# Performance work log

Measured on AMD Instinct MI355X. Metric: run time of the kernel, lower is better.

Reference implementation:

```python
"""Two interleaved hybrid decoder layers (causal).

Layer i uses token mixer (i mod 2): 0 -> forgetting attention (FoX), 1 -> LongNet-style
mixture of dilated sliding-window attentions with a shared T5 relative-position bias.
Every layer is a macaron: x += 1/2 SwiGLU(RMSNorm x); x += mixer(RMSNorm x);
x += cross-attention(RMSNorm x, memory); x += 1/2 SwiGLU(RMSNorm x). One final RMSNorm.

Inputs:  x   (BATCH, SEQ, D_MODEL) float32
         mem (BATCH, N_MEM, D_MODEL) float32
         learned parameters (see setup_inputs)
Output:  (BATCH, SEQ, D_MODEL)
"""
import jax, jax.numpy as jnp
from jax import lax
import numpy as np

D_MODEL = 2048
BATCH = 8
SEQ = 2048
DEPTH = 2

N_MEM = 256
HEAD_DIM = 128
FOX_HEADS = 16
DIL_PATTERNS = ((128, 1), (512, 4), (2048, 16))
DIL_GROUP_HEADS = 6
DIL_HEADS = DIL_GROUP_HEADS * len(DIL_PATTERNS)
CROSS_HEADS = 4
D_FF = 5632
NUM_BUCKETS = 32
MAX_DISTANCE = 2048
Q_BLOCK = 128
N_MIXERS = 2
N_FOX_LAYERS = (DEPTH + 1) // 2
N_DIL_LAYERS = DEPTH // 2
RMS_EPS = 1e-6
NEG_INF = -1e30


def rmsnorm(x, g):
    xf = x.astype(jnp.float32)
    y = xf * lax.rsqrt(jnp.mean(xf * xf, axis=-1, keepdims=True) + RMS_EPS)
    return (y * g.astype(jnp.float32)).astype(x.dtype)


def swiglu(h, w_in, w_out):
    gu = h @ w_in
    gate, up = gu[..., :D_FF], gu[..., D_FF:]
    return (jax.nn.silu(gate) * up) @ w_out


def t5_bucket(dist):
    """Causal T5 bucket of non-negative distances (static numpy ints)."""
    max_exact = NUM_BUCKETS // 2
    d = np.maximum(dist, 1).astype(np.float32)
    large = max_exact + (np.log(d / max_exact) / np.log(MAX_DISTANCE / max_exact)
                         * (NUM_BUCKETS - max_exact)).astype(np.int32)
    large = np.minimum(large, NUM_BUCKETS - 1)
    return np.where(dist < max_exact, dist, large).astype(np.int32)


def fox_mixer(h, w_in, b_f, w_out):
    """Forgetting attention: logit[t,s] += c_t - c_s, c = cumsum(log sigmoid forget gate)."""
    B, S, _ = h.shape
    HD = FOX_HEADS * HEAD_DIM
    proj = h @ w_in
    q = proj[..., :HD].reshape(B, S, FOX_HEADS, HEAD_DIM)
    k = proj[..., HD:2 * HD].reshape(B, S, FOX_HEADS, HEAD_DIM)
    v = proj[..., 2 * HD:3 * HD].reshape(B, S, FOX_HEADS, HEAD_DIM)
    logf = jax.nn.log_sigmoid((proj[..., 3 * HD:] + b_f).astype(jnp.float32))
    c = jnp.cumsum(logf, axis=1).transpose(0, 2, 1)
    scale = HEAD_DIM ** -0.5
    pos = jnp.arange(S)

    def one_block(i):
        start = i * Q_BLOCK
        qb = lax.dynamic_slice_in_dim(q, start, Q_BLOCK, axis=1)
        cq = lax.dynamic_slice_in_dim(c, start, Q_BLOCK, axis=2)
        t = start + jnp.arange(Q_BLOCK)
        logits = (jnp.einsum('bqhd,bshd->bhqs', qb, k).astype(jnp.float32) * scale
                  + cq[..., None] - c[:, :, None, :])
        causal = pos[None, :] <= t[:, None]
        logits = jnp.where(causal[None, None], logits, NEG_INF)
        p = jax.nn.softmax(logits, axis=-1).astype(v.dtype)
        return jnp.einsum('bhqs,bshd->bqhd', p, v)

    o = lax.map(one_block, jnp.arange(S // Q_BLOCK))
    o = o.transpose(1, 0, 2, 3, 4).reshape(B, S, HD)
    return o @ w_out


def dilated_group_attention(q, k, v, bias_gk, dil, n_keys):
    """q,k,v: (B,S,G,dh); keys at t, t-d, t-2d, ... gathered by stride. Returns out, lse."""
    B, S, G, dh = q.shape
    offs = jnp.asarray(np.arange(n_keys) * dil, jnp.int32)
    scale = dh ** -0.5

    def one_block(i):
        start = i * Q_BLOCK
        t = start + jnp.arange(Q_BLOCK)
        idx = t[:, None] - offs[None, :]
        valid = idx >= 0
        idx = jnp.maximum(idx, 0)
        qb = lax.dynamic_slice_in_dim(q, start, Q_BLOCK, axis=1)
        kb = k[:, idx]
        vb = v[:, idx]
        logits = (jnp.einsum('bqgd,bqkgd->bgqk', qb, kb).astype(jnp.float32) * scale
                  + bias_gk[None, :, None, :])
        logits = jnp.where(valid[None, None], logits, NEG_INF)
        m = jnp.max(logits, axis=-1, keepdims=True)
        e = jnp.exp(logits - m)
        den = jnp.sum(e, axis=-1, keepdims=True)
        p = (e / den).astype(v.dtype)
        out = jnp.einsum('bgqk,bqkgd->bqgd', p, vb)
        lse = (m + jnp.log(den))[..., 0].transpose(0, 2, 1)
        return out, lse

    o, lse = lax.map(one_block, jnp.arange(S // Q_BLOCK))
    o = o.transpose(1, 0, 2, 3, 4).reshape(B, S, G, dh)
    lse = lse.transpose(1, 0, 2, 3).reshape(B, S, G)
    return o, lse


def dilated_mixer(h, w_in, w_out, rel_bias):
    """Mixture of dilated causal windows; groups combined by softmax-denominator weights."""
    B, S, _ = h.shape
    n_g = len(DIL_PATTERNS)
    HD = DIL_HEADS * HEAD_DIM
    proj = h @ w_in
    q = proj[..., :HD].reshape(B, S, n_g, DIL_GROUP_HEADS, HEAD_DIM)
    k = proj[..., HD:2 * HD].reshape(B, S, n_g, DIL_GROUP_HEADS, HEAD_DIM)
    v = proj[..., 2 * HD:].reshape(B, S, n_g, DIL_GROUP_HEADS, HEAD_DIM)
    outs, lses = [], []
    for g, (window, dil) in enumerate(DIL_PATTERNS):
        n_keys = window // dil + 1
        buckets = t5_bucket(np.arange(n_keys) * dil)
        bias = rel_bias[buckets][:, g * DIL_GROUP_HEADS:(g + 1) * DIL_GROUP_HEADS]
        bias = bias.T.astype(jnp.float32)
        o, lse = dilated_group_attention(q[:, :, g], k[:, :, g], v[:, :, g], bias, dil, n_keys)
        outs.append(o)
        lses.append(lse)
    o = jnp.stack(outs, axis=2)
    alpha = jax.nn.softmax(jnp.stack(lses, axis=2), axis=2)
    mixed = (o * alpha[..., None].astype(o.dtype)).reshape(B, S, HD)
    return mixed @ w_out


def memory_cross_attention(h, mem_n, w_q, w_kv, w_out):
    B, S, _ = h.shape
    M = mem_n.shape[1]
    q = (h @ w_q).reshape(B, S, CROSS_HEADS, HEAD_DIM)
    kv = (mem_n @ w_kv).reshape(B, M, 2, CROSS_HEADS, HEAD_DIM)
    logits = jnp.einsum('bshd,bmhd->bhsm', q, kv[:, :, 0]).astype(jnp.float32) * HEAD_DIM ** -0.5
    p = jax.nn.softmax(logits, axis=-1).astype(kv.dtype)
    o = jnp.einsum('bhsm,bmhd->bshd', p, kv[:, :, 1]).reshape(B, S, CROSS_HEADS * HEAD_DIM)
    return o @ w_out


def setup_inputs(seed: int = 0) -> dict:
    key = jax.random.key(seed)
    ks = jax.random.split(key, 24)
    f32 = jnp.float32

    def nrm(k, shape, scale):
        return jax.random.normal(k, shape, f32) * scale

    def gain(k, shape):
        return 1.0 + 0.02 * jax.random.normal(k, shape, f32)

    D = D_MODEL
    fox_hd = FOX_HEADS * HEAD_DIM
    dil_hd = DIL_HEADS * HEAD_DIM
    cr_hd = CROSS_HEADS * HEAD_DIM
    return {
        "x": jax.random.normal(ks[0], (BATCH, SEQ, D), f32),
        "mem": jax.random.normal(ks[1], (BATCH, N_MEM, D), f32),
        "ffn1_norm": gain(ks[2], (DEPTH, D)),
        "ffn1_w_in": nrm(ks[3], (DEPTH, D, 2 * D_FF), D ** -0.5),
        "ffn1_w_out": nrm(ks[4], (DEPTH, D_FF, D), D_FF ** -0.5),
        "mix_norm": gain(ks[5], (DEPTH, D)),
        "fox_w_in": nrm(ks[6], (N_FOX_LAYERS, D, 3 * fox_hd + FOX_HEADS), D ** -0.5),
        "fox_b_f": 3.0 + 0.5 * jax.random.normal(ks[7], (N_FOX_LAYERS, FOX_HEADS), f32),
        "fox_w_out": nrm(ks[8], (N_FOX_LAYERS, fox_hd, D), fox_hd ** -0.5),
        "dil_w_in": nrm(ks[9], (N_DIL_LAYERS, D, 3 * dil_hd), D ** -0.5),
        "dil_w_out": nrm(ks[10], (N_DIL_LAYERS, dil_hd, D), dil_hd ** -0.5),
        "rel_bias": nrm(ks[11], (NUM_BUCKETS, DIL_HEADS), 0.3),
        "cross_norm": gain(ks[12], (DEPTH, D)),
        "mem_norm": gain(ks[13], (D,)),
        "cross_w_q": nrm(ks[14], (DEPTH, D, cr_hd), D ** -0.5),
        "cross_w_kv": nrm(ks[15], (DEPTH, D, 2 * cr_hd), D ** -0.5),
        "cross_w_out": nrm(ks[16], (DEPTH, cr_hd, D), cr_hd ** -0.5),
        "ffn2_norm": gain(ks[17], (DEPTH, D)),
        "ffn2_w_in": nrm(ks[18], (DEPTH, D, 2 * D_FF), D ** -0.5),
        "ffn2_w_out": nrm(ks[19], (DEPTH, D_FF, D), D_FF ** -0.5),
        "final_norm": gain(ks[20], (D,)),
    }


def reference(x, mem, ffn1_norm, ffn1_w_in, ffn1_w_out, mix_norm, fox_w_in, fox_b_f,
              fox_w_out, dil_w_in, dil_w_out, rel_bias, cross_norm, mem_norm, cross_w_q,
              cross_w_kv, cross_w_out, ffn2_norm, ffn2_w_in, ffn2_w_out, final_norm):
    mem_n = rmsnorm(mem, mem_norm)
    for i in range(DEPTH):
        x = x + 0.5 * swiglu(rmsnorm(x, ffn1_norm[i]), ffn1_w_in[i], ffn1_w_out[i])
        h = rmsnorm(x, mix_norm[i])
        j = i // N_MIXERS
        if i % N_MIXERS == 0:
            x = x + fox_mixer(h, fox_w_in[j], fox_b_f[j], fox_w_out[j])
        else:
            x = x + dilated_mixer(h, dil_w_in[j], dil_w_out[j], rel_bias)
        x = x + memory_cross_attention(rmsnorm(x, cross_norm[i]), mem_n,
                                       cross_w_q[i], cross_w_kv[i], cross_w_out[i])
        x = x + 0.5 * swiglu(rmsnorm(x, ffn2_norm[i]), ffn2_w_in[i], ffn2_w_out[i])
    return rmsnorm(x, final_norm)
```

## Files before the change

kernel.hip:

```cpp
#include <hip/hip_runtime.h>
#include <hip/hip_cooperative_groups.h>
#include <cstdio>
#include <cstdint>
namespace cg = cooperative_groups;

#define LAS __attribute__((address_space(3)))
#define GAS __attribute__((address_space(1)))
typedef unsigned short bf16_t;
typedef short bf16x8 __attribute__((ext_vector_type(8)));
typedef float f32x4 __attribute__((ext_vector_type(4)));
typedef float f32x16 __attribute__((ext_vector_type(16)));
typedef unsigned u32x4 __attribute__((ext_vector_type(4)));
typedef unsigned u32x2 __attribute__((ext_vector_type(2)));

constexpr int BATCH = 8, SEQ = 2048, DM = 2048, TOK = BATCH * SEQ, NMEM = 256, TMEM = BATCH * NMEM;
constexpr int FOXH = 16, DILH = 18, CRH = 4, DFF = 5632;
constexpr int FOX_N = 6160, FOX_QKV = 6144, DIL_N = 6912, DIL_HD = 2304, CR_HD = 512, CR_KV = 1024;
constexpr int ACT_LD = 6912, HB_LD = 2304;
constexpr float LOG2E = 1.4426950408889634f, LN2 = 0.6931471805599453f;
constexpr float QSCALE = 0.08838834764831845f * 1.4426950408889634f;
constexpr float RMS_EPS = 1e-6f;

constexpr size_t MiB = 1u << 20;
constexpr size_t SZ_FFN_IN = 44 * MiB, SZ_FFN_OUT = 22 * MiB;
// ... 68 lines not shown
            for (int m = 0; m < 4; ++m) rs[ai][m] = 1.0f;
        return;
    }
    if (tag != pm) {
        tag = pm;
#pragma unroll
        for (int ai = 0; ai < 2; ++ai)
#pragma unroll
            for (int m = 0; m < 4; ++m) {
                const float* pp = P + (size_t)(row0 + ai * HALF + m * 16) * 32 + fq * 8; const f32x4 a = *(const GAS f32x4*)pp, b = *(const GAS f32x4*)(pp + 4);
                float s = ((a.x + a.y) + (a.z + a.w)) + ((b.x + b.y) + (b.z + b.w)); s += __shfl_xor(s, 16); s += __shfl_xor(s, 32);
                rs[ai][m] = __builtin_amdgcn_rsqf(s * (1.0f / DM) + RMS_EPS);
                cache[(ai * 4 + m) * 64 + lane] = rs[ai][m];
            }
    } else {
#pragma unroll
        for (int ai = 0; ai < 2; ++ai)
#pragma unroll
            for (int m = 0; m < 4; ++m) rs[ai][m] = cache[(ai * 4 + m) * 64 + lane];
    }
}
struct EpiSwiglu {
    static constexpr bool PERM = true;
    bf16_t* O; const float* P;
    __device__ __forceinline__ void operator()(const f32x4 (&acc)[2][2][4][2], const Unit& u, int wr, int wc, int fr, int fq, LAS float* cache, int& tag) const {
        const int row0 = u.pm * BM + wr * 64 + fr, col0 = u.pn * 128 + wc * 32 + 8 * fq;
        float rs[2][4]; row_rstd(P, u.pm, row0, fq, fr + 16 * fq, cache, tag, rs);
#pragma unroll
        for (int ai = 0; ai < 2; ++ai)
#pragma unroll
            for (int m = 0; m < 4; ++m) {
                bf16_t* rowp = O + (size_t)(row0 + ai * HALF + m * 16) * ACT_LD + col0; const float r = rs[ai][m];
                const float nrl = -LOG2E * r, r2 = r * r;
                const f32x4 ga = acc[ai][0][m][0], gb = acc[ai][0][m][1];
                const f32x4 pa = (ga * acc[ai][1][m][0]) * r2, pb = (gb * acc[ai][1][m][1]) * r2;
                const f32x4 ta = ga * nrl, tb = gb * nrl;
                f32x4 da, db;
#pragma unroll
                for (int j = 0; j < 4; ++j) { da[j] = __builtin_amdgcn_exp2f(ta[j]); db[j] = __builtin_amdgcn_exp2f(tb[j]); }
                da = da + 1.0f; db = db + 1.0f;
#pragma unroll
                for (int j = 0; j < 4; ++j) { da[j] = __builtin_amdgcn_rcpf(da[j]); db[j] = __builtin_amdgcn_rcpf(db[j]); }
                const f32x4 oa = pa * da, ob = pb * db;
                u32x4 w; w.x = cvt_pk_bf16(oa[0], oa[1]); w.y = cvt_pk_bf16(oa[2], oa[3]); w.z = cvt_pk_bf16(ob[0], ob[1]); w.w = cvt_pk_bf16(ob[2], ob[3]);
                *(GAS u32x4*)rowp = w;
            }
    }
};
struct EpiResid {
    static constexpr bool PERM = true;
    const float* base32; bf16_t* xb; float* out32; float alpha; float* P;
    __device__ __forceinline__ void operator()(const f32x4 (&acc)[2][2][4][2], const Unit& u, int wr, int wc, int fr, int fq, LAS float* cache, int& tag) const {
        const int row0 = u.pm * BM + wr * 64 + fr, col0 = u.pn * BM + wc * 32 + 8 * fq;
        if (!base32) {
            u32x4 xv[2][4][2];
#pragma unroll
            for (int ai = 0; ai < 2; ++ai)
#pragma unroll
                for (int m = 0; m < 4; ++m)
#pragma unroll
                    for (int bj = 0; bj < 2; ++bj) xv[ai][m][bj] = *(const GAS u32x4*)(xb + (size_t)(row0 + ai * HALF + m * 16) * DM + col0 + bj * HALF);
            asm volatile("" ::: "memory");
#pragma unroll
            for (int ai = 0; ai < 2; ++ai)
#pragma unroll
                for (int m = 0; m < 4; ++m) {
                    const int row = row0 + ai * HALF + m * 16; const size_t off = (size_t)row * DM + col0; float ss = 0.f;
#pragma unroll
                    for (int bj = 0; bj < 2; ++bj) {
                        const u32x4 b = xv[ai][m][bj];
                        f32x4 x0 = (f32x4){bf_lo(b.x), bf_hi(b.x), bf_lo(b.y), bf_hi(b.y)}, x1 = (f32x4){bf_lo(b.z), bf_hi(b.z), bf_lo(b.w), bf_hi(b.w)};
                        x0 = x0 + acc[ai][bj][m][0] * alpha; x1 = x1 + acc[ai][bj][m][1] * alpha;
                        ss += ((x0.x * x0.x + x0.y * x0.y) + (x0.z * x0.z + x0.w * x0.w)) + ((x1.x * x1.x + x1.y * x1.y) + (x1.z * x1.z + x1.w * x1.w));
                        if (out32) { *(GAS f32x4*)(out32 + off + bj * HALF) = x0; *(GAS f32x4*)(out32 + off + bj * HALF + 4) = x1; }
                        else { u32x4 w; w.x = cvt_pk_bf16(x0.x, x0.y); w.y = cvt_pk_bf16(x0.z, x0.w); w.z = cvt_pk_bf16(x1.x, x1.y); w.w = cvt_pk_bf16(x1.z, x1.w); *(GAS u32x4*)(xb + off + bj * HALF) = w; }
                    }
                    ss += __shfl_xor(ss, 16); ss += __shfl_xor(ss, 32); if (fq == 0) ((GAS float*)P)[(size_t)row * 32 + u.pn * 4 + wc] = ss;
                }
            return;
        }
#pragma unroll
        for (int ai = 0; ai < 2; ++ai)
#pragma unroll
            for (int m = 0; m < 4; ++m) {
                const int row = row0 + ai * HALF + m * 16; const size_t off = (size_t)row * DM + col0; float ss = 0.f;
#pragma unroll
                for (int bj = 0; bj < 2; ++bj) {
                    f32x4 x0, x1;
                    if (base32) { x0 = *(const GAS f32x4*)(base32 + off + bj * HALF); x1 = *(const GAS f32x4*)(base32 + off + bj * HALF + 4); }
                    else { const u32x4 b = *(const GAS u32x4*)(xb + off + bj * HALF); x0 = (f32x4){bf_lo(b.x), bf_hi(b.x), bf_lo(b.y), bf_hi(b.y)}; x1 = (f32x4){bf_lo(b.z), bf_hi(b.z), bf_lo(b.w), bf_hi(b.w)}; }
                    x0 = x0 + acc[ai][bj][m][0] * alpha; x1 = x1 + acc[ai][bj][m][1] * alpha;
                    ss += ((x0.x * x0.x + x0.y * x0.y) + (x0.z * x0.z + x0.w * x0.w)) + ((x1.x * x1.x + x1.y * x1.y) + (x1.z * x1.z + x1.w * x1.w));
                    if (out32) { *(GAS f32x4*)(out32 + off + bj * HALF) = x0; *(GAS f32x4*)(out32 + off + bj * HALF + 4) = x1; }
                    else { u32x4 w; w.x = cvt_pk_bf16(x0.x, x0.y); w.y = cvt_pk_bf16(x0.z, x0.w); w.z = cvt_pk_bf16(x1.x, x1.y); w.w = cvt_pk_bf16(x1.z, x1.w); *(GAS u32x4*)(xb + off + bj * HALF) = w; }
                }
                ss += __shfl_xor(ss, 16); ss += __shfl_xor(ss, 32); if (fq == 0) ((GAS float*)P)[(size_t)row * 32 + u.pn * 4 + wc] = ss;
                if (m & 1) asm volatile("" ::: "memory");
            }
    }
};
struct EpiProj {
    static constexpr bool PERM = true;
    bf16_t* O0; int ld0; int nscale; float scale0; int gate_tile; float* gate; bf16_t* O1; int ld1; const float* P;
    __device__ __forceinline__ void operator()(const f32x4 (&acc)[2][2][4][2], const Unit& u, int wr, int wc, int fr, int fq, LAS float* cache, int& tag) const {
        const int row0 = u.pm * BM + wr * 64 + fr;
        float rs[2][4]; row_rstd(u.g ? nullptr : P, u.pm, row0, fq, fr + 16 * fq, cache, tag, rs);
        if (u.g == 0 && u.pn == gate_tile) {
            if (wc == 0 && fq < 2) {
#pragma unroll
                for (int ai = 0; ai < 2; ++ai)
#pragma unroll
                    for (int m = 0; m < 4; ++m) { float* gp = gate + (size_t)(row0 + ai * HALF + m * 16) * 16 + 8 * fq; *(GAS f32x4*)gp = acc[ai][0][m][0] * rs[ai][m]; *(GAS f32x4*)(gp + 4) = acc[ai][0][m][1] * rs[ai][m]; }
            }
            return;
        }
        bf16_t* base = u.g ? O1 : O0; const int ld = u.g ? ld1 : ld0; const float sc = (u.g == 0 && u.pn < nscale) ? scale0 : 1.0f;
        const int col0 = u.pn * BM + wc * 32 + 8 * fq;
#pragma unroll
        for (int ai = 0; ai < 2; ++ai)
#pragma unroll
            for (int m = 0; m < 4; ++m) {
                bf16_t* rowp = base + (size_t)(row0 + ai * HALF + m * 16) * ld + col0; const float r = sc * rs[ai][m];
#pragma unroll
                for (int bj = 0; bj < 2; ++bj) { const f32x4 v0 = acc[ai][bj][m][0] * r, v1 = acc[ai][bj][m][1] * r; u32x4 w; w.x = cvt_pk_bf16(v0[0], v0[1]); w.y = cvt_pk_bf16(v0[2], v0[3]); w.z = cvt_pk_bf16(v1[0], v1[1]); w.w = cvt_pk_bf16(v1[2], v1[3]);
                    *(GAS u32x4*)(rowp + bj * HALF) = w; }
            }
    }
};

template <class Epi>
__device__ __forceinline__ void gemm_phase(LAS unsigned char* lds, const GemmSet g, const Order& S, const Epi& E) {
    int tid = threadIdx.x; asm volatile("" : "+v"(tid));
    const int wid = __builtin_amdgcn_readfirstlane(tid >> 6), lane = tid & 63, wr = wid >> 2, wc = wid & 3, fr = lane & 15, fq = lane >> 4;
// ... 37 lines not shown
    PG8_STAGE(PG8_SB(0, 0), cB, voffB); PG8_STAGE(PG8_SB(0, 1), cB + hstep, voffB); PG8_STAGE(PG8_SA(0, 0), cA, voffA); PG8_STAGE(PG8_SA(0, 1), cA + hstepA, voffA);
    if (wr == 1) PG8_BAR;
    PG8_WAIT_V(2); PG8_BAR;
    PG8_STAGE(PG8_SB(1, 0), cB + kstep, voffB); PG8_STAGE(PG8_SA(1, 0), cA + kstep, voffA); PG8_STAGE(PG8_SB(1, 1), cB + hstep + kstep, voffB);
    PG8_WAIT_V(6); PG8_BAR;
    for (;;) {
        const bool has_next = S.next(ui + 1, nxt);
        const char* nA = has_next ? (const char*)(nxt.g ? g.A1 : g.A0) + (size_t)nxt.pm * tstepA : cA; const char* nB = has_next ? (const char*)(nxt.g ? g.B1 : g.B0) + (size_t)nxt.pn * tstep : cB;
        for (int t = 0; t < nt; t += 2) {
            const bool last = (t == nt - 2);
            const char* a1 = cA + (size_t)(t + 1) * kstep;
            const char* a2 = last ? nA : cA + (size_t)(t + 2) * kstep; const char* b2 = last ? nB : cB + (size_t)(t + 2) * kstep;
            const char* a3 = a2 + kstep; const char* b3 = b2 + kstep;
            PG8_LDB(B0, 0, 0); PG8_LDB(B1, 0, 1); PG8_SCHED; PG8_LDA(At, 0, 0); PG8_STAGE(PG8_SA(1, 1), a1 + hstepA, voffA);
            PG8_WAIT_V(8); PG8_WAIT_L(0); PG8_BAR; PG8_MMA(0, 0, At, B0); PG8_MMA(0, 1, At, B1); PG8_BAR; PG8_SCHED;
            PG8_LDA(At, 0, 1); PG8_STAGE(PG8_SB(0, 0), b2, voffB); PG8_STAGE(PG8_SB(0, 1), b2 + hstep, voffB); PG8_STAGE(PG8_SA(0, 0), a2, voffA);
            PG8_WAIT_V(8); PG8_WAIT_L(0); PG8_BAR; PG8_MMA(1, 0, At, B0); PG8_MMA(1, 1, At, B1); PG8_BAR; PG8_SCHED;
            PG8_LDB(B0, 1, 0); PG8_LDB(B1, 1, 1); PG8_SCHED; PG8_LDA(At, 1, 0); PG8_STAGE(PG8_SA(0, 1), a2 + hstepA, voffA);
            PG8_WAIT_V(8); PG8_WAIT_L(0); PG8_BAR; PG8_MMA(0, 0, At, B0); PG8_MMA(0, 1, At, B1); PG8_BAR; PG8_SCHED;
            PG8_LDA(At, 1, 1); PG8_STAGE(PG8_SB(1, 0), b3, voffB); PG8_STAGE(PG8_SB(1, 1), b3 + hstep, voffB); PG8_STAGE(PG8_SA(1, 0), a3, voffA);
            PG8_WAIT_V(8); PG8_WAIT_L(0); PG8_BAR; PG8_MMA(1, 0, At, B0); PG8_MMA(1, 1, At, B1); PG8_BAR; PG8_SCHED;
        }
        if (wr == 0) PG8_BAR;
        E(acc, cur, wr, wc, fr, fq, rcache, rtag);
        if (!has_next) break;
#pragma unroll
        for (int a = 0; a < 2; ++a)
#pragma unroll
            for (int b = 0; b < 2; ++b)
#pragma unroll
                for (int m = 0; m < 4; ++m)
#pragma unroll
                    for (int n = 0; n < 2; ++n) acc[a][b][m][n] = (f32x4){0.f, 0.f, 0.f, 0.f};
        cur = nxt; cA = nA; cB = nB; ++ui;
        if (wr == 1) PG8_BAR;
    }
    PG8_WAIT_V(0);
    PG8_BAR;
#undef PG8_SA
#undef PG8_SB
#undef PG8_STAGE
#undef PG8_LDA
#undef PG8_LDB
#undef PG8_MMA
#undef PG8_WAIT_V
#undef PG8_WAIT_L
#undef PG8_BAR
#undef PG8_SCHED
}
}

namespace att {
constexpr int KROW = 272, VROW = 144, KBUF = 64 * KROW, VBUF = 128 * VROW;
constexpr int OFF_K = 0, OFF_V = 2 * KBUF, OFF_BIAS = OFF_V + 2 * VBUF, OFF_RED = OFF_BIAS + 8192;
struct Args {
    const bf16_t* Q; const bf16_t* K; const bf16_t* V; bf16_t* O; float* lse;
    int q_pitch, kv_pitch, o_pitch, lse_pitch;
    int q_tok0, k_tok0, dil, logL;
    int q0, kt_lo, kt_hi;
    const float* aux; float bf;
};
__device__ __forceinline__ int crow(int r, int hi) { return (r & 3) + 8 * (r >> 2) + 4 * hi; }

template <int MODE>
__device__ __forceinline__ void unit(LAS unsigned char* lds, const Args& a) {
    int tid = threadIdx.x; asm volatile("" : "+v"(tid));
    const int lane = tid & 63, wid = __builtin_amdgcn_readfirstlane(tid >> 6), r32 = lane & 31, hi = lane >> 5;
    const int Lm1 = (1 << a.logL) - 1;
#define ATOK(base, p) ((base) + ((p) >> a.logL) + ((p) & Lm1) * a.dil)
    LAS float* bl = (LAS float*)(lds + OFF_BIAS);
    if (MODE == 1) {
        LAS float* red = (LAS float*)(lds + OFF_RED);
        const float* gz = a.aux + (size_t)a.k_tok0 * 16;
        float v[4];
#pragma unroll
        for (int e = 0; e < 4; ++e) { const float y = ((const GAS float*)gz)[(size_t)(4 * tid + e) * 16] + a.bf; v[e] = fminf(y, 0.f) - log1pf(expf(-fabsf(y))); }
        v[1] += v[0]; v[2] += v[1]; v[3] += v[2];
        const float tot = v[3]; float sc = tot;
#pragma unroll
        for (int o = 1; o < 64; o <<= 1) { const float n = __shfl_up(sc, o); if (lane >= o) sc += n; }
        if (lane == 63) red[wid] = sc;
        __syncthreads();
        float woff = 0.f;
        for (int w = 0; w < wid; ++w) woff += red[w];
        const float excl = woff + sc - tot;
#pragma unroll
        for (int e = 0; e < 4; ++e) bl[4 * tid + e] = -(excl + v[e]) * LOG2E;
    } else if (MODE == 2) {
        if (tid < 320) bl[tid] = -1e30f;
        __syncthreads();
        if (tid <= 128) {
            const int d = tid * a.dil; int bucket;
            if (d < 16) bucket = d;
            else {
                bucket = 16 + (d >= 22) + (d >= 30) + (d >= 40) + (d >= 54) + (d >= 73) + (d >= 99) + (d >= 134) + (d >= 182) + (d >= 246) + (d >= 332) + (d >= 450) + (d >= 609) + (d >= 825) + (d >= 1117) + (d >= 1513);
            }
            bl[96 + tid] = ((const GAS float*)a.aux)[bucket * DILH] * LOG2E;
        }
    }
    const int qlo = a.q0 + 32 * wid, qp = qlo + r32;
    const size_t qtok = (size_t)ATOK(a.q_tok0, qp);
    bf16x8 qf[8];
    { const bf16_t* qrow = a.Q + qtok * a.q_pitch + 8 * hi;
#pragma unroll
      for (int ks = 0; ks < 8; ++ks) qf[ks] = *(const GAS bf16x8*)(qrow + 16 * ks); }
    f32x16 o[4];
#pragma unroll
    for (int db = 0; db < 4; ++db)
#pragma unroll
        for (int r = 0; r < 16; ++r) o[db][r] = 0.f;
    float mrun = -1e29f, lrun = 0.f;
    u32x4 kreg[2], vreg[2];
#define LOAD_TILE(kt) do { _Pragma("unroll") for (int i_ = 0; i_ < 2; ++i_) { const int id_ = tid + 512 * i_; \
        { const int row_ = id_ >> 4, ch_ = id_ & 15, kp_ = 64 * (kt) + row_; kreg[i_] = *(const GAS u32x4*)(a.K + (size_t)ATOK(a.k_tok0, kp_) * a.kv_pitch + ch_ * 8); } \
        { const int kv_ = id_ & 63, ch_ = id_ >> 6, kp_ = 64 * (kt) + kv_; vreg[i_] = *(const GAS u32x4*)(a.V + (size_t)ATOK(a.k_tok0, kp_) * a.kv_pitch + ch_ * 8); } } } while (0)
#define STORE_TILE(buf) do { _Pragma("unroll") for (int i_ = 0; i_ < 2; ++i_) { const int id_ = tid + 512 * i_; \
        { const int row_ = id_ >> 4, ch_ = id_ & 15; *(LAS u32x4*)(lds + OFF_K + (buf) * KBUF + row_ * KROW + ch_ * 16) = kreg[i_]; } \
        { const int kv_ = id_ & 63, ch_ = id_ >> 6; const int pos_ = (kv_ & ~15) | (kv_ & 3) | ((kv_ & 4) << 1) | ((kv_ & 8) >> 1); \
          LAS unsigned short* vp_ = (LAS unsigned short*)(lds + OFF_V + (buf) * VBUF + (8 * ch_) * VROW + pos_ * 2); \
          _Pragma("unroll") for (int e_ = 0; e_ < 8; ++e_) vp_[e_ * (VROW / 2)] = (unsigned short)(vreg[i_][e_ >> 1] >> (16 * (e_ & 1))); } } } while (0)
    constexpr bool REV = (MODE == 1);
    const int ntile = a.kt_hi - a.kt_lo;
    LOAD_TILE(REV ? a.kt_hi - 1 : a.kt_lo); STORE_TILE(0);
    __syncthreads();
    for (int it = 0; it < ntile; ++it) {
        const int kt = REV ? a.kt_hi - 1 - it : a.kt_lo + it;
        const int buf = it & 1;
        const bool more = it + 1 < ntile;
        if (more) LOAD_TILE(REV ? kt - 1 : kt + 1);
        const int klo = 64 * kt;
        bool skip = false, need_mask = false;
        if (MODE == 1) { skip = klo > qlo + 31; need_mask = klo + 63 > qlo; }
        if (MODE == 2) { skip = (klo > qlo + 31) || (klo + 63 < qlo - 128) || ((klo >> a.logL) != (qlo >> a.logL)); need_mask = true; }
        if (!skip) {
            f32x16 s0, s1;
#pragma unroll
            for (int r = 0; r < 16; ++r) { s0[r] = 0.f; s1[r] = 0.f; }
            const LAS unsigned char* kb = lds + OFF_K + buf * KBUF + r32 * KROW + hi * 16;
#pragma unroll
            for (int ks = 0; ks < 8; ++ks) {
                const bf16x8 a0 = *(const LAS bf16x8*)(kb + ks * 32); const bf16x8 a1 = *(const LAS bf16x8*)(kb + 32 * KROW + ks * 32);
                s0 = __builtin_amdgcn_mfma_f32_32x32x16_bf16(a0, qf[ks], s0, 0, 0, 0); s1 = __builtin_amdgcn_mfma_f32_32x32x16_bf16(a1, qf[ks], s1, 0, 0, 0);
            }
            if (MODE == 1) {
#pragma unroll
                for (int g4 = 0; g4 < 4; ++g4) { const f32x4 b0 = *(const LAS f32x4*)(bl + klo + 8 * g4 + 4 * hi), b1 = *(const LAS f32x4*)(bl + klo + 32 + 8 * g4 + 4 * hi);
#pragma unroll
                    for (int j = 0; j < 4; ++j) { s0[4 * g4 + j] += b0[j]; s1[4 * g4 + j] += b1[j]; } }
                if (need_mask) {
#pragma unroll
                    for (int r = 0; r < 16; ++r) { const int kp0 = klo + crow(r, hi); if (kp0 > qp) s0[r] = -1e30f; if (kp0 + 32 > qp) s1[r] = -1e30f; }
                }
            }
            if (MODE == 2) {
                const LAS float* tb = bl + (qp - klo - 4 * hi + 96 - 59);
#pragma unroll
                for (int r = 0; r < 16; ++r) { const int c = (r & 3) + 8 * (r >> 2); s0[r] += tb[59 - c]; s1[r] += tb[59 - c - 32]; }
            }
#define MX3(a_, b_, c_) __builtin_fmaxf(__builtin_fmaxf((a_), (b_)), (c_))
            float ma = MX3(s0[0], s0[1], s1[0]), mb = MX3(s0[2], s0[3], s1[1]); ma = MX3(ma, s1[2], s1[3]);
#pragma unroll
            for (int r = 4; r < 16; r += 4) { ma = MX3(ma, s0[r], s0[r + 1]); mb = MX3(mb, s0[r + 2], s0[r + 3]); ma = MX3(ma, s1[r], s1[r + 1]); mb = MX3(mb, s1[r + 2], s1[r + 3]); }
#undef MX3
            float rm = fmaxf(ma, mb);
            rm = fmaxf(rm, __shfl_xor(rm, 32));
            const float mn = fmaxf(mrun, rm); const float alpha = __builtin_amdgcn_exp2f(mrun - mn); mrun = mn;
            float ps = 0.f;
#pragma unroll
            for (int r = 0; r < 16; ++r) { s0[r] = __builtin_amdgcn_exp2f(s0[r] - mn); s1[r] = __builtin_amdgcn_exp2f(s1[r] - mn); ps += s0[r] + s1[r]; }
            lrun = lrun * alpha + ps;
            if (__any(alpha != 1.0f)) {
#pragma unroll
                for (int db = 0; db < 4; ++db)
#pragma unroll
                    for (int r = 0; r < 16; ++r) o[db][r] *= alpha;
            }
            bf16x8 pj[4];
#pragma unroll
            for (int jj = 0; jj < 2; ++jj) {
                u32x4 w0, w1;
                w0.x = cvt_pk_bf16(s0[8 * jj + 0], s0[8 * jj + 1]); w0.y = cvt_pk_bf16(s0[8 * jj + 2], s0[8 * jj + 3]); w0.z = cvt_pk_bf16(s0[8 * jj + 4], s0[8 * jj + 5]); w0.w = cvt_pk_bf16(s0[8 * jj + 6], s0[8 * jj + 7]);
                w1.x = cvt_pk_bf16(s1[8 * jj + 0], s1[8 * jj + 1]); w1.y = cvt_pk_bf16(s1[8 * jj + 2], s1[8 * jj + 3]); w1.z = cvt_pk_bf16(s1[8 * jj + 4], s1[8 * jj + 5]); w1.w = cvt_pk_bf16(s1[8 * jj + 6], s1[8 * jj + 7]);
                pj[jj] = __builtin_bit_cast(bf16x8, w0); pj[2 + jj] = __builtin_bit_cast(bf16x8, w1);
            }
            const LAS unsigned char* vb = lds + OFF_V + buf * VBUF + r32 * VROW + hi * 16;
#pragma unroll
            for (int db = 0; db < 4; ++db)
#pragma unroll
                for (int j = 0; j < 4; ++j) { const bf16x8 va = *(const LAS bf16x8*)(vb + db * 32 * VROW + j * 32); o[db] = __builtin_amdgcn_mfma_f32_32x32x16_bf16(va, pj[j], o[db], 0, 0, 0); }
        }
        if (more) STORE_TILE(buf ^ 1);
        __syncthreads();
    }
    lrun += __shfl_xor(lrun, 32);
    const float inv = 1.0f / lrun;
    bf16_t* orow = a.O + qtok * a.o_pitch;
#pragma unroll
    for (int db = 0; db < 4; ++db)
#pragma unroll
        for (int g4 = 0; g4 < 4; ++g4) { u32x2 w; w.x = cvt_pk_bf16(o[db][4 * g4] * inv, o[db][4 * g4 + 1] * inv); w.y = cvt_pk_bf16(o[db][4 * g4 + 2] * inv, o[db][4 * g4 + 3] * inv);
            *(GAS u32x2*)(orow + 32 * db + 8 * g4 + 4 * hi) = w; }
    if (MODE == 2) { if (hi == 0) ((GAS float*)a.lse)[qtok * a.lse_pitch] = (mrun + log2f(lrun)) * LN2; }
#undef LOAD_TILE
#undef STORE_TILE
#undef ATOK
}
}


__device__ __forceinline__ unsigned xb_xcc_id() { return (unsigned)__builtin_amdgcn_s_getreg((3 << 11) | 20) & 0xFu; }
__device__ __forceinline__ void group_barrier(unsigned* cnt, unsigned n, int wb) {
    asm volatile("s_waitcnt vmcnt(0)" ::: "memory");
    __syncthreads();
    if (threadIdx.x == 0) {
        if (wb) { __builtin_amdgcn_fence(__ATOMIC_RELEASE, "agent"); asm volatile("s_waitcnt vmcnt(0)" ::: "memory"); }
        const unsigned old = __hip_atomic_fetch_add(cnt, 1u, __ATOMIC_RELAXED, __HIP_MEMORY_SCOPE_AGENT);
        const unsigned target = (old / n + 1u) * n;
        unsigned sp = 0u;
        while (__hip_atomic_load(cnt, __ATOMIC_RELAXED, __HIP_MEMORY_SCOPE_AGENT) < target) { __builtin_amdgcn_s_sleep(1); if (++sp > (1u << 26)) break; }
        __builtin_amdgcn_fence(__ATOMIC_ACQUIRE, "agent");
        asm volatile("s_waitcnt vmcnt(0)" ::: "memory");
    }
    __syncthreads();
}
struct Topo {
    unsigned* xcnt; unsigned* pcnt; unsigned nx, np; int wb, fast;
    int b0, NB, nloc, k;
    int pm, member;
};

__device__ __forceinline__ int dest_row(int kind, int n) { if (kind == 0) return n; const int half = n >= DFF ? 1 : 0, c = n - half * DFF; return 256 * (c >> 7) + 128 * half + (c & 127); }
__device__ __forceinline__ void transpose_item(const float* W, int K, int N, bf16_t* WT, int kind, const float* gfold, LAS float* scr, int item, int lane) {
    const int nblk = (N + 31) / 32, kb = item / nblk, nb = item % nblk, k0 = 64 * kb, n0 = 32 * nb;
    const int nn = n0 + 4 * (lane & 7); const bool ok = nn < N;
    f32x4 v[8];
#pragma unroll
    for (int i = 0; i < 8; ++i) { const int kk = 8 * i + (lane >> 3); v[i] = ok ? __builtin_nontemporal_load((const GAS f32x4*)(W + (size_t)(k0 + kk) * N + nn)) : (f32x4){0.f, 0.f, 0.f, 0.f}; }
    if (gfold) {
#pragma unroll
        for (int i = 0; i < 8; ++i) v[i] = v[i] * ((const GAS float*)gfold)[k0 + 8 * i + (lane >> 3)];
    }
#pragma unroll
    for (int i = 0; i < 8; ++i) { LAS float* d = scr + (8 * i + (lane >> 3)) * 33 + 4 * (lane & 7); d[0] = v[i].x; d[1] = v[i].y; d[2] = v[i].z; d[3] = v[i].w; }
    asm volatile("s_waitcnt lgkmcnt(0)" ::: "memory");
    const int c = lane & 7;
#pragma unroll
    for (int j = 0; j < 4; ++j) { const int n = (lane >> 3) + 8 * j; const LAS float* s = scr + (8 * c) * 33 + n;
        u32x4 o; o.x = cvt_pk_bf16(s[0 * 33], s[1 * 33]); o.y = cvt_pk_bf16(s[2 * 33], s[3 * 33]); o.z = cvt_pk_bf16(s[4 * 33], s[5 * 33]); o.w = cvt_pk_bf16(s[6 * 33], s[7 * 33]);
        *(GAS u32x4*)(WT + (size_t)dest_row(kind, n0 + n) * K + k0 + 8 * c) = o; }
    asm volatile("s_waitcnt lgkmcnt(0)" ::: "memory");
}
__device__ __forceinline__ void convert_matrix(const float* W, int K, int N, bf16_t* WT, int kind, const float* gfold, LAS float* scr, int gw, int ngw, int lane) {
    asm volatile("" : "+v"(lane));
    const int nitems = (K / 64) * ((N + 31) / 32);
    for (int it = gw; it < nitems; it += ngw) transpose_item(W, K, N, WT, kind, gfold, scr, it, lane);
}
__device__ __forceinline__ void gate_mini(const bf16_t* xb, const float* P, const bf16_t* Wg, float* gate, int row0, int tid) {
// ... 269 lines not shown
```

Measured before the change: 5.648 ms.

## Triple-buffer K tiles and stagger QK across warp halves in attention

Restructures the attention inner loop so K tiles are triple-buffered in LDS and prefetched two tiles ahead, while V stays double-buffered. Half of the warps (wid>=4) compute QK for the next tile before the barrier, skewing their MFMA work against softmax/PV of the other half to improve overlap. It also removes a specialized bf16 residual epilogue path that batched all loads up front, falling back to the generic per-row path. This costs extra LDS and registers for held scores, which may reduce occupancy.

```diff
diff --git a/kernel.hip b/kernel.hip
--- a/kernel.hip
+++ b/kernel.hip
@@ -144,33 +144,6 @@
     const float* base32; bf16_t* xb; float* out32; float alpha; float* P;
     __device__ __forceinline__ void operator()(const f32x4 (&acc)[2][2][4][2], const Unit& u, int wr, int wc, int fr, int fq, LAS float* cache, int& tag) const {
         const int row0 = u.pm * BM + wr * 64 + fr, col0 = u.pn * BM + wc * 32 + 8 * fq;
-        if (!base32) {
-            u32x4 xv[2][4][2];
-#pragma unroll
-            for (int ai = 0; ai < 2; ++ai)
-#pragma unroll
-                for (int m = 0; m < 4; ++m)
-#pragma unroll
-                    for (int bj = 0; bj < 2; ++bj) xv[ai][m][bj] = *(const GAS u32x4*)(xb + (size_t)(row0 + ai * HALF + m * 16) * DM + col0 + bj * HALF);
-            asm volatile("" ::: "memory");
-#pragma unroll
-            for (int ai = 0; ai < 2; ++ai)
-#pragma unroll
-                for (int m = 0; m < 4; ++m) {
-                    const int row = row0 + ai * HALF + m * 16; const size_t off = (size_t)row * DM + col0; float ss = 0.f;
-#pragma unroll
-                    for (int bj = 0; bj < 2; ++bj) {
-                        const u32x4 b = xv[ai][m][bj];
-                        f32x4 x0 = (f32x4){bf_lo(b.x), bf_hi(b.x), bf_lo(b.y), bf_hi(b.y)}, x1 = (f32x4){bf_lo(b.z), bf_hi(b.z), bf_lo(b.w), bf_hi(b.w)};
-                        x0 = x0 + acc[ai][bj][m][0] * alpha; x1 = x1 + acc[ai][bj][m][1] * alpha;
-                        ss += ((x0.x * x0.x + x0.y * x0.y) + (x0.z * x0.z + x0.w * x0.w)) + ((x1.x * x1.x + x1.y * x1.y) + (x1.z * x1.z + x1.w * x1.w));
-                        if (out32) { *(GAS f32x4*)(out32 + off + bj * HALF) = x0; *(GAS f32x4*)(out32 + off + bj * HALF + 4) = x1; }
-                        else { u32x4 w; w.x = cvt_pk_bf16(x0.x, x0.y); w.y = cvt_pk_bf16(x0.z, x0.w); w.z = cvt_pk_bf16(x1.x, x1.y); w.w = cvt_pk_bf16(x1.z, x1.w); *(GAS u32x4*)(xb + off + bj * HALF) = w; }
-                    }
-                    ss += __shfl_xor(ss, 16); ss += __shfl_xor(ss, 32); if (fq == 0) ((GAS float*)P)[(size_t)row * 32 + u.pn * 4 + wc] = ss;
-                }
-            return;
-        }
 #pragma unroll
         for (int ai = 0; ai < 2; ++ai)
 #pragma unroll
@@ -314,7 +287,7 @@
 
 namespace att {
 constexpr int KROW = 272, VROW = 144, KBUF = 64 * KROW, VBUF = 128 * VROW;
-constexpr int OFF_K = 0, OFF_V = 2 * KBUF, OFF_BIAS = OFF_V + 2 * VBUF, OFF_RED = OFF_BIAS + 8192;
+constexpr int OFF_K = 0, OFF_V = 3 * KBUF, OFF_BIAS = OFF_V + 2 * VBUF, OFF_RED = OFF_BIAS + 8192;
 struct Args {
     const bf16_t* Q; const bf16_t* K; const bf16_t* V; bf16_t* O; float* lse;
     int q_pitch, kv_pitch, o_pitch, lse_pitch;
@@ -323,6 +296,67 @@
     const float* aux; float bf;
 };
 __device__ __forceinline__ int crow(int r, int hi) { return (r & 3) + 8 * (r >> 2) + 4 * hi; }
+
+__device__ __forceinline__ void att_qk(LAS unsigned char* lds, const int kbuf, const bf16x8 (&qf)[8], f32x16& s0, f32x16& s1, const int r32, const int hi) {
+#pragma unroll
+    for (int r = 0; r < 16; ++r) { s0[r] = 0.f; s1[r] = 0.f; }
+    const LAS unsigned char* kb = lds + OFF_K + kbuf * KBUF + r32 * KROW + hi * 16;
+#pragma unroll
+    for (int ks = 0; ks < 8; ++ks) {
+        const bf16x8 a0 = *(const LAS bf16x8*)(kb + ks * 32); const bf16x8 a1 = *(const LAS bf16x8*)(kb + 32 * KROW + ks * 32);
+        s0 = __builtin_amdgcn_mfma_f32_32x32x16_bf16(a0, qf[ks], s0, 0, 0, 0); s1 = __builtin_amdgcn_mfma_f32_32x32x16_bf16(a1, qf[ks], s1, 0, 0, 0);
+    }
+}
+template <int MODE>
+__device__ __forceinline__ void att_smpv(LAS unsigned char* lds, const int vbuf, const int klo, const bool need_mask, f32x16& s0, f32x16& s1, f32x16 (&o)[4], float& mrun, float& lrun,
+                                         const LAS float* bl, const int qp, const int r32, const int hi) {
+    if (MODE == 1) {
+#pragma unroll
+        for (int g4 = 0; g4 < 4; ++g4) { const f32x4 b0 = *(const LAS f32x4*)(bl + klo + 8 * g4 + 4 * hi), b1 = *(const LAS f32x4*)(bl + klo + 32 + 8 * g4 + 4 * hi);
+#pragma unroll
+            for (int j = 0; j < 4; ++j) { s0[4 * g4 + j] += b0[j]; s1[4 * g4 + j] += b1[j]; } }
+        if (need_mask) {
+#pragma unroll
+            for (int r = 0; r < 16; ++r) { const int kp0 = klo + crow(r, hi); if (kp0 > qp) s0[r] = -1e30f; if (kp0 + 32 > qp) s1[r] = -1e30f; }
+        }
+    }
+    if (MODE == 2) {
+        const LAS float* tb = bl + (qp - klo - 4 * hi + 96 - 59);
+#pragma unroll
+        for (int r = 0; r < 16; ++r) { const int c = (r & 3) + 8 * (r >> 2); s0[r] += tb[59 - c]; s1[r] += tb[59 - c - 32]; }
+    }
+#define MX3(a_, b_, c_) __builtin_fmaxf(__builtin_fmaxf((a_), (b_)), (c_))
+    float ma = MX3(s0[0], s0[1], s1[0]), mb = MX3(s0[2], s0[3], s1[1]); ma = MX3(ma, s1[2], s1[3]);
+#pragma unroll
+    for (int r = 4; r < 16; r += 4) { ma = MX3(ma, s0[r], s0[r + 1]); mb = MX3(mb, s0[r + 2], s0[r + 3]); ma = MX3(ma, s1[r], s1[r + 1]); mb = MX3(mb, s1[r + 2], s1[r + 3]); }
+#undef MX3
+    float rm = fmaxf(ma, mb);
+    rm = fmaxf(rm, __shfl_xor(rm, 32));
+    const float mn = fmaxf(mrun, rm); const float alpha = __builtin_amdgcn_exp2f(mrun - mn); mrun = mn;
+    float ps = 0.f;
+#pragma unroll
+    for (int r = 0; r < 16; ++r) { s0[r] = __builtin_amdgcn_exp2f(s0[r] - mn); s1[r] = __builtin_amdgcn_exp2f(s1[r] - mn); ps += s0[r] + s1[r]; }
+    lrun = lrun * alpha + ps;
+    if (__any(alpha != 1.0f)) {
+#pragma unroll
+        for (int db = 0; db < 4; ++db)
+#pragma unroll
+            for (int r = 0; r < 16; ++r) o[db][r] *= alpha;
+    }
+    bf16x8 pj[4];
+#pragma unroll
+    for (int jj = 0; jj < 2; ++jj) {
+        u32x4 w0, w1;
+        w0.x = cvt_pk_bf16(s0[8 * jj + 0], s0[8 * jj + 1]); w0.y = cvt_pk_bf16(s0[8 * jj + 2], s0[8 * jj + 3]); w0.z = cvt_pk_bf16(s0[8 * jj + 4], s0[8 * jj + 5]); w0.w = cvt_pk_bf16(s0[8 * jj + 6], s0[8 * jj + 7]);
+        w1.x = cvt_pk_bf16(s1[8 * jj + 0], s1[8 * jj + 1]); w1.y = cvt_pk_bf16(s1[8 * jj + 2], s1[8 * jj + 3]); w1.z = cvt_pk_bf16(s1[8 * jj + 4], s1[8 * jj + 5]); w1.w = cvt_pk_bf16(s1[8 * jj + 6], s1[8 * jj + 7]);
+        pj[jj] = __builtin_bit_cast(bf16x8, w0); pj[2 + jj] = __builtin_bit_cast(bf16x8, w1);
+    }
+    const LAS unsigned char* vb = lds + OFF_V + vbuf * VBUF + r32 * VROW + hi * 16;
+#pragma unroll
+    for (int db = 0; db < 4; ++db)
+#pragma unroll
+        for (int j = 0; j < 4; ++j) { const bf16x8 va = *(const LAS bf16x8*)(vb + db * 32 * VROW + j * 32); o[db] = __builtin_amdgcn_mfma_f32_32x32x16_bf16(va, pj[j], o[db], 0, 0, 0); }
+}
 
 template <int MODE>
 __device__ __forceinline__ void unit(LAS unsigned char* lds, const Args& a) {
@@ -373,87 +407,49 @@
         for (int r = 0; r < 16; ++r) o[db][r] = 0.f;
     float mrun = -1e29f, lrun = 0.f;
     u32x4 kreg[2], vreg[2];
-#define LOAD_TILE(kt) do { _Pragma("unroll") for (int i_ = 0; i_ < 2; ++i_) { const int id_ = tid + 512 * i_; \
-        { const int row_ = id_ >> 4, ch_ = id_ & 15, kp_ = 64 * (kt) + row_; kreg[i_] = *(const GAS u32x4*)(a.K + (size_t)ATOK(a.k_tok0, kp_) * a.kv_pitch + ch_ * 8); } \
-        { const int kv_ = id_ & 63, ch_ = id_ >> 6, kp_ = 64 * (kt) + kv_; vreg[i_] = *(const GAS u32x4*)(a.V + (size_t)ATOK(a.k_tok0, kp_) * a.kv_pitch + ch_ * 8); } } } while (0)
-#define STORE_TILE(buf) do { _Pragma("unroll") for (int i_ = 0; i_ < 2; ++i_) { const int id_ = tid + 512 * i_; \
-        { const int row_ = id_ >> 4, ch_ = id_ & 15; *(LAS u32x4*)(lds + OFF_K + (buf) * KBUF + row_ * KROW + ch_ * 16) = kreg[i_]; } \
-        { const int kv_ = id_ & 63, ch_ = id_ >> 6; const int pos_ = (kv_ & ~15) | (kv_ & 3) | ((kv_ & 4) << 1) | ((kv_ & 8) >> 1); \
-          LAS unsigned short* vp_ = (LAS unsigned short*)(lds + OFF_V + (buf) * VBUF + (8 * ch_) * VROW + pos_ * 2); \
-          _Pragma("unroll") for (int e_ = 0; e_ < 8; ++e_) vp_[e_ * (VROW / 2)] = (unsigned short)(vreg[i_][e_ >> 1] >> (16 * (e_ & 1))); } } } while (0)
+#define LOAD_K(kt) do { _Pragma("unroll") for (int i_ = 0; i_ < 2; ++i_) { const int id_ = tid + 512 * i_; const int row_ = id_ >> 4, ch_ = id_ & 15, kp_ = 64 * (kt) + row_; \
+        kreg[i_] = *(const GAS u32x4*)(a.K + (size_t)ATOK(a.k_tok0, kp_) * a.kv_pitch + ch_ * 8); } } while (0)
+#define LOAD_V(kt) do { _Pragma("unroll") for (int i_ = 0; i_ < 2; ++i_) { const int id_ = tid + 512 * i_; const int kv_ = id_ & 63, ch_ = id_ >> 6, kp_ = 64 * (kt) + kv_; \
+        vreg[i_] = *(const GAS u32x4*)(a.V + (size_t)ATOK(a.k_tok0, kp_) * a.kv_pitch + ch_ * 8); } } while (0)
+#define STORE_K(buf) do { _Pragma("unroll") for (int i_ = 0; i_ < 2; ++i_) { const int id_ = tid + 512 * i_; const int row_ = id_ >> 4, ch_ = id_ & 15; \
+        *(LAS u32x4*)(lds + OFF_K + (buf) * KBUF + row_ * KROW + ch_ * 16) = kreg[i_]; } } while (0)
+#define STORE_V(buf) do { _Pragma("unroll") for (int i_ = 0; i_ < 2; ++i_) { const int id_ = tid + 512 * i_; const int kv_ = id_ & 63, ch_ = id_ >> 6; \
+        const int pos_ = (kv_ & ~15) | (kv_ & 3) | ((kv_ & 4) << 1) | ((kv_ & 8) >> 1); \
+        LAS unsigned short* vp_ = (LAS unsigned short*)(lds + OFF_V + (buf) * VBUF + (8 * ch_) * VROW + pos_ * 2); \
+        _Pragma("unroll") for (int e_ = 0; e_ < 8; ++e_) vp_[e_ * (VROW / 2)] = (unsigned short)(vreg[i_][e_ >> 1] >> (16 * (e_ & 1))); } } while (0)
     constexpr bool REV = (MODE == 1);
     const int ntile = a.kt_hi - a.kt_lo;
-    LOAD_TILE(REV ? a.kt_hi - 1 : a.kt_lo); STORE_TILE(0);
+    const bool late = wid >= 4;
+#define KT_OF(it_) (REV ? a.kt_hi - 1 - (it_) : a.kt_lo + (it_))
+#define SKIP_OF(kt_, sk_, nm_) do { const int kl_ = 64 * (kt_); sk_ = false; nm_ = false; \
+        if (MODE == 1) { sk_ = kl_ > qlo + 31; nm_ = kl_ + 63 > qlo; } \
+        if (MODE == 2) { sk_ = (kl_ > qlo + 31) || (kl_ + 63 < qlo - 128) || ((kl_ >> a.logL) != (qlo >> a.logL)); nm_ = true; } } while (0)
+    LOAD_K(KT_OF(0)); LOAD_V(KT_OF(0)); STORE_K(0); STORE_V(0);
+    if (ntile > 1) { LOAD_K(KT_OF(1)); STORE_K(1); LOAD_V(KT_OF(1)); }
+    if (ntile > 2) LOAD_K(KT_OF(2));
     __syncthreads();
+    f32x16 s0, s1;
+    if (late) { bool sk, nm; SKIP_OF(KT_OF(0), sk, nm); (void)nm; if (!sk) att_qk(lds, 0, qf, s0, s1, r32, hi); }
+    int kb3 = 0;
     for (int it = 0; it < ntile; ++it) {
-        const int kt = REV ? a.kt_hi - 1 - it : a.kt_lo + it;
-        const int buf = it & 1;
-        const bool more = it + 1 < ntile;
-        if (more) LOAD_TILE(REV ? kt - 1 : kt + 1);
-        const int klo = 64 * kt;
-        bool skip = false, need_mask = false;
-        if (MODE == 1) { skip = klo > qlo + 31; need_mask = klo + 63 > qlo; }
-        if (MODE == 2) { skip = (klo > qlo + 31) || (klo + 63 < qlo - 128) || ((klo >> a.logL) != (qlo >> a.logL)); need_mask = true; }
-        if (!skip) {
-            f32x16 s0, s1;
-#pragma unroll
-            for (int r = 0; r < 16; ++r) { s0[r] = 0.f; s1[r] = 0.f; }
-            const LAS unsigned char* kb = lds + OFF_K + buf * KBUF + r32 * KROW + hi * 16;
-#pragma unroll
-            for (int ks = 0; ks < 8; ++ks) {
-                const bf16x8 a0 = *(const LAS bf16x8*)(kb + ks * 32); const bf16x8 a1 = *(const LAS bf16x8*)(kb + 32 * KROW + ks * 32);
-                s0 = __builtin_amdgcn_mfma_f32_32x32x16_bf16(a0, qf[ks], s0, 0, 0, 0); s1 = __builtin_amdgcn_mfma_f32_32x32x16_bf16(a1, qf[ks], s1, 0, 0, 0);
-            }
-            if (MODE == 1) {
-#pragma unroll
-                for (int g4 = 0; g4 < 4; ++g4) { const f32x4 b0 = *(const LAS f32x4*)(bl + klo + 8 * g4 + 4 * hi), b1 = *(const LAS f32x4*)(bl + klo + 32 + 8 * g4 + 4 * hi);
-#pragma unroll
-                    for (int j = 0; j < 4; ++j) { s0[4 * g4 + j] += b0[j]; s1[4 * g4 + j] += b1[j]; } }
-                if (need_mask) {
-#pragma unroll
-                    for (int r = 0; r < 16; ++r) { const int kp0 = klo + crow(r, hi); if (kp0 > qp) s0[r] = -1e30f; if (kp0 + 32 > qp) s1[r] = -1e30f; }
-                }
-            }
-            if (MODE == 2) {
-                const LAS float* tb = bl + (qp - klo - 4 * hi + 96 - 59);
-#pragma unroll
-                for (int r = 0; r < 16; ++r) { const int c = (r & 3) + 8 * (r >> 2); s0[r] += tb[59 - c]; s1[r] += tb[59 - c - 32]; }
-            }
-#define MX3(a_, b_, c_) __builtin_fmaxf(__builtin_fmaxf((a_), (b_)), (c_))
-            float ma = MX3(s0[0], s0[1], s1[0]), mb = MX3(s0[2], s0[3], s1[1]); ma = MX3(ma, s1[2], s1[3]);
-#pragma unroll
-            for (int r = 4; r < 16; r += 4) { ma = MX3(ma, s0[r], s0[r + 1]); mb = MX3(mb, s0[r + 2], s0[r + 3]); ma = MX3(ma, s1[r], s1[r + 1]); mb = MX3(mb, s1[r + 2], s1[r + 3]); }
-#undef MX3
-            float rm = fmaxf(ma, mb);
-            rm = fmaxf(rm, __shfl_xor(rm, 32));
-            const float mn = fmaxf(mrun, rm); const float alpha = __builtin_amdgcn_exp2f(mrun - mn); mrun = mn;
-            float ps = 0.f;
-#pragma unroll
-            for (int r = 0; r < 16; ++r) { s0[r] = __builtin_amdgcn_exp2f(s0[r] - mn); s1[r] = __builtin_amdgcn_exp2f(s1[r] - mn); ps += s0[r] + s1[r]; }
-            lrun = lrun * alpha + ps;
-            if (__any(alpha != 1.0f)) {
-#pragma unroll
-                for (int db = 0; db < 4; ++db)
-#pragma unroll
-                    for (int r = 0; r < 16; ++r) o[db][r] *= alpha;
-            }
-            bf16x8 pj[4];
-#pragma unroll
-            for (int jj = 0; jj < 2; ++jj) {
-                u32x4 w0, w1;
-                w0.x = cvt_pk_bf16(s0[8 * jj + 0], s0[8 * jj + 1]); w0.y = cvt_pk_bf16(s0[8 * jj + 2], s0[8 * jj + 3]); w0.z = cvt_pk_bf16(s0[8 * jj + 4], s0[8 * jj + 5]); w0.w = cvt_pk_bf16(s0[8 * jj + 6], s0[8 * jj + 7]);
-                w1.x = cvt_pk_bf16(s1[8 * jj + 0], s1[8 * jj + 1]); w1.y = cvt_pk_bf16(s1[8 * jj + 2], s1[8 * jj + 3]); w1.z = cvt_pk_bf16(s1[8 * jj + 4], s1[8 * jj + 5]); w1.w = cvt_pk_bf16(s1[8 * jj + 6], s1[8 * jj + 7]);
-                pj[jj] = __builtin_bit_cast(bf16x8, w0); pj[2 + jj] = __builtin_bit_cast(bf16x8, w1);
-            }
-            const LAS unsigned char* vb = lds + OFF_V + buf * VBUF + r32 * VROW + hi * 16;
-#pragma unroll
-            for (int db = 0; db < 4; ++db)
-#pragma unroll
-                for (int j = 0; j < 4; ++j) { const bf16x8 va = *(const LAS bf16x8*)(vb + db * 32 * VROW + j * 32); o[db] = __builtin_amdgcn_mfma_f32_32x32x16_bf16(va, pj[j], o[db], 0, 0, 0); }
-        }
-        if (more) STORE_TILE(buf ^ 1);
+        const int kt = KT_OF(it), kb3n = kb3 == 2 ? 0 : kb3 + 1, kb3nn = kb3n == 2 ? 0 : kb3n + 1;
+        bool sk, nm; SKIP_OF(kt, sk, nm);
+        if (!late && !sk) att_qk(lds, kb3, qf, s0, s1, r32, hi);
+        if (!sk) att_smpv<MODE>(lds, it & 1, 64 * kt, nm, s0, s1, o, mrun, lrun, bl, qp, r32, hi);
+        if (late && it + 1 < ntile) { bool sk1, nm1; SKIP_OF(KT_OF(it + 1), sk1, nm1); (void)nm1; if (!sk1) att_qk(lds, kb3n, qf, s0, s1, r32, hi); }
+        if (it + 1 < ntile) STORE_V((it + 1) & 1);
+        if (it + 2 < ntile) STORE_K(kb3nn);
+        if (it + 3 < ntile) LOAD_K(KT_OF(it + 3));
+        if (it + 2 < ntile) LOAD_V(KT_OF(it + 2));
         __syncthreads();
-    }
+        kb3 = kb3n;
+    }
+#undef LOAD_K
+#undef LOAD_V
+#undef STORE_K
+#undef STORE_V
+#undef KT_OF
+#undef SKIP_OF
     lrun += __shfl_xor(lrun, 32);
     const float inv = 1.0f / lrun;
     bf16_t* orow = a.O + qtok * a.o_pitch;
@@ -463,8 +459,6 @@
         for (int g4 = 0; g4 < 4; ++g4) { u32x2 w; w.x = cvt_pk_bf16(o[db][4 * g4] * inv, o[db][4 * g4 + 1] * inv); w.y = cvt_pk_bf16(o[db][4 * g4 + 2] * inv, o[db][4 * g4 + 3] * inv);
             *(GAS u32x2*)(orow + 32 * db + 8 * g4 + 4 * hi) = w; }
     if (MODE == 2) { if (hi == 0) ((GAS float*)a.lse)[qtok * a.lse_pitch] = (mrun + log2f(lrun)) * LN2; }
-#undef LOAD_TILE
-#undef STORE_TILE
 #undef ATOK
 }
 }
```

Result: no change. 5.642 ms (-0.1%).
